# Performance work log

Measured on AMD Instinct MI355X. Metric: run time of the kernel, lower is better.

The kernel has to match this reference:

```python
"""Hybrid decoder layer: parallel gated branches (stick-breaking attention, RWKV-7 time mixing, memory cross-attention) + SwiGLU FFN.

Inputs:  x (BATCH, SEQ, D_MODEL) float32, mem (BATCH, N_MEM, D_MODEL) float32, per-layer parameters stacked on a leading DEPTH axis.
Output:  (BATCH, SEQ, D_MODEL) float32.

Per layer:
  xn = RMSNorm(h)
  P  = xn @ W_in     (single combined projection; columns partitioned into
                      [SB q,k,v | RWKV r,k,v,w_down,a_down,g_down | memory q | 3 branch gates])
  u_sb  = StickBreaking(q,k,v) @ W_sb_o          (strictly causal, QK-norm, no positional encoding)
  u_rw  = RWKV7(token-shifted RWKV columns) @ W_rw_o   (data-dependent decay, delta-rule state)
  u_mem = CrossAttn(q, RMSNorm(mem)) @ W_mem_o   (4 heads, QK-norm, softmax over 256 memory tokens)
  h  = h + (sig(g_sb)*u_sb + sig(g_rw)*u_rw + sig(g_mem)*u_mem) @ W_out
  h  = h + SwiGLU(RMSNorm(h))
"""
import jax, jax.numpy as jnp
from jax import lax

D_MODEL = 4096
BATCH = 1
SEQ = 8192
DEPTH = 1

N_MEM = 256
MEM_HEADS = 4
MEM_WIDTH = D_MODEL // 4
MEM_HEAD_DIM = MEM_WIDTH // MEM_HEADS
SB_HEAD_DIM = 128
SB_WIDTH = 3 * D_MODEL // 8
SB_HEADS = SB_WIDTH // SB_HEAD_DIM
SB_BLOCK = 128
RW_HEAD_DIM = 64
RW_WIDTH = 3 * D_MODEL // 8
RW_HEADS = RW_WIDTH // RW_HEAD_DIM
RW_DECAY_LORA = 128
RW_ICLR_LORA = 128
RW_GATE_LORA = 480
RW_SEG = 3 * RW_WIDTH + RW_DECAY_LORA + RW_ICLR_LORA + RW_GATE_LORA
RW_SPLITS = [RW_WIDTH, 2 * RW_WIDTH, 3 * RW_WIDTH,
             3 * RW_WIDTH + RW_DECAY_LORA,
             3 * RW_WIDTH + RW_DECAY_LORA + RW_ICLR_LORA]
RW_GN_EPS = 64e-5
N_BRANCHES = 3
IN_SPLITS = [SB_WIDTH, 2 * SB_WIDTH, 3 * SB_WIDTH,
             3 * SB_WIDTH + RW_SEG,
             3 * SB_WIDTH + RW_SEG + MEM_WIDTH]
IN_COLS = 3 * SB_WIDTH + RW_SEG + MEM_WIDTH + N_BRANCHES * D_MODEL
D_FF = -(-8 * D_MODEL // (3 * 256)) * 256
RMS_EPS = 1e-6


def rms_norm(x, g, eps=RMS_EPS):
    xf = x.astype(jnp.float32)
    y = xf * lax.rsqrt(jnp.mean(xf * xf, axis=-1, keepdims=True) + eps)
    return (y * g.astype(jnp.float32)).astype(x.dtype)


def token_shift(c, mix):
    prev = jnp.pad(c, ((0, 0), (1, 0), (0, 0)))[:, :-1]
    return c + (prev - c) * mix


def stick_breaking_attention(q, k, v):
    B, T, H, hd = q.shape
    nb = T // SB_BLOCK
    scale = hd ** -0.5
    qb = jnp.moveaxis(q.reshape(B, nb, SB_BLOCK, H, hd), 1, 0)
    kf = k.astype(jnp.float32)
    vf = v.astype(jnp.float32)
    key_pos = jnp.arange(T)

    def block(args):
        q_blk, i = args
        z = jnp.einsum('bqhd,bkhd->bhqk', q_blk.astype(jnp.float32), kf) * scale
        q_pos = i * SB_BLOCK + jnp.arange(SB_BLOCK)
        causal = key_pos[None, :] < q_pos[:, None]
        sp = jnp.where(causal, jax.nn.softplus(z), 0.0)
        tail = lax.cumsum(sp, axis=3, reverse=True)
        weights = jnp.exp(jnp.where(causal, z - tail, -jnp.inf))
        return jnp.einsum('bhqk,bkhd->bqhd', weights, vf)

    ob = lax.map(block, (qb, jnp.arange(nb)))
    return jnp.moveaxis(ob, 0, 1).reshape(B, T, H, hd).astype(q.dtype)


def rwkv7_time_mix(seg, mix, w0, w_up, a0, a_up, g_up, k_k, k_a, r_k, ln_g, ln_b):
    dt = seg.dtype
    seg = token_shift(seg, mix).astype(jnp.float32)
    r, k, v, wd, ad, gd = jnp.split(seg, RW_SPLITS, axis=-1)
    B, T, _ = r.shape
    f32 = lambda t: t.astype(jnp.float32)
    w_log = -jax.nn.softplus(-(f32(w0) + jnp.tanh(wd) @ f32(w_up))) - 0.5
    decay = jnp.exp(-jnp.exp(w_log))
    a = jax.nn.sigmoid(f32(a0) + ad @ f32(a_up))
    g = jax.nn.sigmoid(gd) @ f32(g_up)
    heads = lambda t: t.reshape(B, T, RW_HEADS, RW_HEAD_DIM)
    kk = heads(k * f32(k_k))
    kk = kk / jnp.maximum(jnp.sqrt(jnp.sum(kk * kk, axis=-1, keepdims=True)), 1e-12)
    k = k * (1.0 + (a - 1.0) * f32(k_a))
    r, k, v, a, decay = heads(r), heads(k), heads(v), heads(a), heads(decay)

    def step(S, inp):
        r_t, w_t, k_t, v_t, kk_t, a_t = inp
        sa = jnp.einsum('bhvk,bhk->bhv', S, -kk_t)
        S = (S * w_t[:, :, None, :]
             + jnp.einsum('bhv,bhk->bhvk', sa, kk_t * a_t)
             + jnp.einsum('bhv,bhk->bhvk', v_t, k_t))
        y_t = jnp.einsum('bhvk,bhk->bhv', S, r_t)
        return S, y_t

    tm = lambda t: jnp.moveaxis(t, 1, 0)
    S0 = jnp.zeros((B, RW_HEADS, RW_HEAD_DIM, RW_HEAD_DIM), jnp.float32)
    _, y = lax.scan(step, S0, (tm(r), tm(decay), tm(k), tm(v), tm(kk), tm(a)))
    y = jnp.moveaxis(y, 0, 1)
    mu = jnp.mean(y, axis=-1, keepdims=True)
    var = jnp.mean(jnp.square(y - mu), axis=-1, keepdims=True)
    y = ((y - mu) * lax.rsqrt(var + RW_GN_EPS)).reshape(B, T, RW_WIDTH) * f32(ln_g) + f32(ln_b)
    bonus = jnp.sum(r * k * f32(r_k), axis=-1, keepdims=True) * v
    y = y + bonus.reshape(B, T, RW_WIDTH)
    return (y * g).astype(dt)


def memory_cross_attention(q, mem_n, w_kv, q_g, k_g):
    B, T, _ = q.shape
    M = mem_n.shape[1]
    mk, mv = jnp.split(mem_n @ w_kv, 2, axis=-1)
    q = rms_norm(q.reshape(B, T, MEM_HEADS, MEM_HEAD_DIM), q_g)
    mk = rms_norm(mk.reshape(B, M, MEM_HEADS, MEM_HEAD_DIM), k_g)
    mv = mv.reshape(B, M, MEM_HEADS, MEM_HEAD_DIM)
    s = jnp.einsum('bthd,bmhd->bhtm', q.astype(jnp.float32), mk.astype(jnp.float32)) * MEM_HEAD_DIM ** -0.5
    p = jax.nn.softmax(s, axis=-1)
    o = jnp.einsum('bhtm,bmhd->bthd', p, mv.astype(jnp.float32))
    return o.reshape(B, T, MEM_WIDTH).astype(q.dtype)


def setup_inputs(seed: int = 0) -> dict:
    key = jax.random.key(seed)
    ks = iter(jax.random.split(key, 32))
    L = DEPTH
    f = jnp.float32

    def nrm(shape, fan_in):
        return jax.random.normal(next(ks), shape, f) * fan_in ** -0.5

    def gain(shape):
        return 1.0 + 0.02 * jax.random.normal(next(ks), shape, f)

    def small(shape, s):
        return s * jax.random.normal(next(ks), shape, f)

    return {
        "x": jax.random.normal(next(ks), (BATCH, SEQ, D_MODEL), f),
        "mem": jax.random.normal(next(ks), (BATCH, N_MEM, D_MODEL), f),
        "attn_norm_g": gain((L, D_MODEL)),
        "mem_norm_g": gain((L, D_MODEL)),
        "w_in": nrm((L, D_MODEL, IN_COLS), D_MODEL),
        "sb_q_norm_g": gain((L, SB_HEAD_DIM)),
        "sb_k_norm_g": gain((L, SB_HEAD_DIM)),
        "rw_mix": jax.random.uniform(next(ks), (L, RW_SEG), f),
        "rw_w0": jax.random.uniform(next(ks), (L, RW_WIDTH), f, minval=-6.0, maxval=-1.0),
        "rw_w_up": nrm((L, RW_DECAY_LORA, RW_WIDTH), RW_DECAY_LORA),
        "rw_a0": small((L, RW_WIDTH), 0.1),
        "rw_a_up": nrm((L, RW_ICLR_LORA, RW_WIDTH), RW_ICLR_LORA),
        "rw_g_up": nrm((L, RW_GATE_LORA, RW_WIDTH), RW_GATE_LORA),
        "rw_k_k": 0.85 + small((L, RW_WIDTH), 0.02),
        "rw_k_a": gain((L, RW_WIDTH)),
        "rw_r_k": small((L, RW_HEADS, RW_HEAD_DIM), 0.1),
        "rw_ln_g": gain((L, RW_WIDTH)),
        "rw_ln_b": small((L, RW_WIDTH), 0.02),
        "mem_w_kv": nrm((L, D_MODEL, 2 * MEM_WIDTH), D_MODEL),
        "mem_q_norm_g": gain((L, MEM_HEAD_DIM)),
        "mem_k_norm_g": gain((L, MEM_HEAD_DIM)),
        "w_sb_o": nrm((L, SB_WIDTH, D_MODEL), SB_WIDTH),
        "w_rw_o": nrm((L, RW_WIDTH, D_MODEL), RW_WIDTH),
        "w_mem_o": nrm((L, MEM_WIDTH, D_MODEL), MEM_WIDTH),
        "w_out": nrm((L, D_MODEL, D_MODEL), D_MODEL),
        "ffn_norm_g": gain((L, D_MODEL)),
        "w_gate": nrm((L, D_MODEL, D_FF), D_MODEL),
        "w_up": nrm((L, D_MODEL, D_FF), D_MODEL),
        "w_down": nrm((L, D_FF, D_MODEL), D_FF),
    }


def reference(x, mem, attn_norm_g, mem_norm_g, w_in, sb_q_norm_g, sb_k_norm_g,
              rw_mix, rw_w0, rw_w_up, rw_a0, rw_a_up, rw_g_up, rw_k_k, rw_k_a,
              rw_r_k, rw_ln_g, rw_ln_b, mem_w_kv, mem_q_norm_g, mem_k_norm_g,
              w_sb_o, w_rw_o, w_mem_o, w_out, ffn_norm_g, w_gate, w_up, w_down):
    B, T, _ = x.shape
    h = x
    for l in range(DEPTH):
        xn = rms_norm(h, attn_norm_g[l])
        p = xn @ w_in[l]
        sb_q, sb_k, sb_v, rw_seg, mem_q, gates = jnp.split(p, IN_SPLITS, axis=-1)

        sb_heads = lambda t: t.reshape(B, T, SB_HEADS, SB_HEAD_DIM)
        q = rms_norm(sb_heads(sb_q), sb_q_norm_g[l])
        k = rms_norm(sb_heads(sb_k), sb_k_norm_g[l])
        o_sb = stick_breaking_attention(q, k, sb_heads(sb_v)).reshape(B, T, SB_WIDTH)
        u_sb = o_sb @ w_sb_o[l]

        o_rw = rwkv7_time_mix(rw_seg, rw_mix[l], rw_w0[l], rw_w_up[l], rw_a0[l], rw_a_up[l],
                              rw_g_up[l], rw_k_k[l], rw_k_a[l], rw_r_k[l], rw_ln_g[l], rw_ln_b[l])
        u_rw = o_rw @ w_rw_o[l]

        mem_n = rms_norm(mem, mem_norm_g[l])
        o_mem = memory_cross_attention(mem_q, mem_n, mem_w_kv[l], mem_q_norm_g[l], mem_k_norm_g[l])
        u_mem = o_mem @ w_mem_o[l]

        g_sb, g_rw, g_mem = jnp.split(jax.nn.sigmoid(gates), N_BRANCHES, axis=-1)
        merged = g_sb * u_sb + g_rw * u_rw + g_mem * u_mem
        h = h + merged @ w_out[l]

        hn = rms_norm(h, ffn_norm_g[l])
        h = h + (jax.nn.silu(hn @ w_gate[l]) * (hn @ w_up[l])) @ w_down[l]
    return h
```

## Files before the change

kernel.hip:

```cpp
#include <hip/hip_runtime.h>
#include <cstdio>
#include <cstdint>

#ifndef MK_PER_PHASE
#define MK_PER_PHASE 0
#endif

constexpr int T = 8192, D = 4096, NMEM = 256;
constexpr int SBW = 1536, RWW = 1536, MEMW = 1024, RWSEG = 5344, DFF = 11008;
constexpr int NIN_ORIG = 23264, NINP = 23296;
constexpr int PQ = 0, PK = 1536, PV = 3072, PRW = 4608, PMQ = 9984, PG = 11008;
constexpr float RMS_EPS = 1e-6f, GN_EPS = 64e-5f;

constexpr size_t MiB = 1u << 20;
constexpr size_t WS_CTL = 0, CTL_ZERO_BYTES = 256 * 1024;
constexpr size_t WS_WIN_T = 1 * MiB;
constexpr size_t WS_WCAT_T = WS_WIN_T + 182 * MiB;
constexpr size_t WS_WOUT_T = WS_WCAT_T + 32 * MiB;
constexpr size_t WS_WKV_T = WS_WOUT_T + 32 * MiB;
constexpr size_t WS_LBWA = WS_WKV_T + 16 * MiB;
constexpr size_t WS_LBG = WS_LBWA + 2 * MiB;
constexpr size_t WS_XN = WS_LBG + 2 * MiB;
constexpr size_t WS_MEMN = WS_XN + 64 * MiB;
constexpr size_t WS_P = WS_MEMN + 2 * MiB;
// ... 26 lines not shown
constexpr size_t WS_MERGED = WS_R;
constexpr size_t WS_H1 = WS_LATE;
constexpr size_t WS_ACT = WS_P;
static_assert(WS_H1 + 128 * MiB <= WS_EARLY_END && WS_WD_T + 86 * MiB <= WS_R + 4 * RSZ, "H1 / W_down copy homes");
static_assert(WS_END <= 1454ull * MiB, "workspace map exceeds the guaranteed 4x largest tensor");

constexpr int CW_TMO = 0, CW_CODE = 1, CW_BAR = 4096, CW_Q1 = 32768, CW_Q2 = 32768 + 64;

constexpr int RING_BYTES = 131072, LDSCTL_OFF = 159744, MISC_OFF = LDSCTL_OFF + 320, LDS_BYTES = 163840;
constexpr int NWAVES = 8;

#define GAS __attribute__((address_space(1)))
#define LAS __attribute__((address_space(3)))
typedef unsigned short bf16;
typedef unsigned v4u __attribute__((ext_vector_type(4)));
typedef unsigned v2u __attribute__((ext_vector_type(2)));
typedef float f32x4 __attribute__((ext_vector_type(4)));
typedef float f32x2 __attribute__((ext_vector_type(2)));
typedef float f32x16 __attribute__((ext_vector_type(16)));
typedef short bf16x8 __attribute__((ext_vector_type(8)));
typedef short s16x4 __attribute__((ext_vector_type(4)));
typedef GAS unsigned gu32;

__device__ __forceinline__ unsigned f2bf(float f) { unsigned u = __builtin_bit_cast(unsigned, f); return (u + 0x7fffu + ((u >> 16) & 1u)) >> 16; }
__device__ __forceinline__ unsigned pk2(float lo, float hi) { return f2bf(lo) | (f2bf(hi) << 16); }
__device__ __forceinline__ float bflo(unsigned w) { return __builtin_bit_cast(float, w << 16); }
__device__ __forceinline__ float bfhi(unsigned w) { return __builtin_bit_cast(float, w & 0xffff0000u); }
__device__ __forceinline__ float fexp(float x) { return __builtin_amdgcn_exp2f(x * 1.44269504088896f); }
__device__ __forceinline__ float flog(float x) { return __builtin_amdgcn_logf(x) * 0.693147180559945f; }
__device__ __forceinline__ float frcp(float x) { return __builtin_amdgcn_rcpf(x); }
__device__ __forceinline__ float sigmoidf_(float x) { return frcp(1.0f + fexp(-x)); }
__device__ __forceinline__ float softplusf_(float x) { return fmaxf(x, 0.f) + flog(1.0f + fexp(-fabsf(x))); }
__device__ __forceinline__ float wave_sum(float v) {
#pragma unroll
    for (int o = 1; o < 64; o <<= 1) v += __shfl_xor(v, o);
    return v;
}
__device__ __forceinline__ float dpp_f(float x, const int ctrl_sel) {
    return x;
}
#define DPP_ADD(x, ctrl) ((x) + __builtin_bit_cast(float, __builtin_amdgcn_update_dpp(0, __builtin_bit_cast(int, (x)), (ctrl), 0xF, 0xF, true)))
#define DPP_MAX(x, ctrl) fmaxf((x), __builtin_bit_cast(float, __builtin_amdgcn_update_dpp(0, __builtin_bit_cast(int, (x)), (ctrl), 0xF, 0xF, true)))
__device__ __forceinline__ float quad_bcast(float x, int g) {
    const int xi = __builtin_bit_cast(int, x);
    switch (g) {
        case 0: return __builtin_bit_cast(float, __builtin_amdgcn_update_dpp(0, xi, 0x00, 0xF, 0xF, true));
        case 1: return __builtin_bit_cast(float, __builtin_amdgcn_update_dpp(0, xi, 0x55, 0xF, 0xF, true));
        case 2: return __builtin_bit_cast(float, __builtin_amdgcn_update_dpp(0, xi, 0xAA, 0xF, 0xF, true));
// ... 441 lines not shown
    gu32* ctl = (gu32*)(ws + WS_CTL);
    for (int u = threadIdx.x; u < (LDS_BYTES - LDSCTL_OFF) / 4; u += NWAVES * 64) ((LAS unsigned*)(lds + LDSCTL_OFF))[u] = 0u;
#define PHASE_IDS() int tid = threadIdx.x; asm volatile("" : "+v"(tid)); const int lane = tid & 63, wave = __builtin_amdgcn_readfirstlane(tid >> 6), gw = bx * NWAVES + wave; (void)lane; (void)gw
    __syncthreads();
#if MK_PER_PHASE
    XcdBarrier bar; bar.bar = (unsigned*)(ctl + CW_BAR); bar.x = 0; bar.st = nullptr;
#define GRID_BAR() do { } while (0)
#else
    XcdBarrier bar = xcd_barrier_post((unsigned*)(ctl + CW_BAR), MISC + 8);
#define GRID_BAR() xcd_barrier(bar)
#endif
    const int lo = args.ph_lo, hi = args.ph_hi;
#define IN(k) (lo <= (k) && (k) < hi)
#define BOTH(k) (IN(k) && IN((k) + 1))

    bf16* WIN_T = (bf16*)(ws + WS_WIN_T); bf16* WCAT_T = (bf16*)(ws + WS_WCAT_T); bf16* WOUT_T = (bf16*)(ws + WS_WOUT_T); bf16* WKV_T = (bf16*)(ws + WS_WKV_T);
    bf16* LBWA = (bf16*)(ws + WS_LBWA); bf16* LBG = (bf16*)(ws + WS_LBG); bf16* XN = (bf16*)(ws + WS_XN); bf16* MEMN = (bf16*)(ws + WS_MEMN); bf16* P = (bf16*)(ws + WS_P);
    float* R_R = (float*)(ws + WS_R); float* R_W = (float*)(ws + WS_R + RSZ); float* R_KP = (float*)(ws + WS_R + 2 * RSZ); float* R_V = (float*)(ws + WS_R + 3 * RSZ);
    float* R_KK = (float*)(ws + WS_R + 4 * RSZ); float* R_NB = (float*)(ws + WS_R + 5 * RSZ);
    bf16* GB = (bf16*)(ws + WS_G); float* Y = (float*)(ws + WS_Y); bf16* OCAT = (bf16*)(ws + WS_OCAT);
    bf16* QN = (bf16*)(ws + WS_QN); bf16* KN = (bf16*)(ws + WS_KN); bf16* VT = (bf16*)(ws + WS_VT); bf16* MQN = (bf16*)(ws + WS_MQN);
    bf16* MKRAW = (bf16*)(ws + WS_MKRAW); bf16* MKN = (bf16*)(ws + WS_MKN); bf16* MVT = (bf16*)(ws + WS_MVT);
    float* SM = (float*)(ws + WS_SM); bf16* PM = (bf16*)(ws + WS_PM); bf16* LA1 = (bf16*)(ws + WS_LA1); bf16* LA2 = (bf16*)(ws + WS_LA2);
    float* S0ALL = R_R;     float* BONUS = (float*)(ws + WS_BONUS);
    float* PHIT = (float*)(ws + WS_PHIT); float* PCT = (float*)(ws + WS_PCT); float* SLOCT = (float*)(ws + WS_SLOCT);
    bf16* WGU_T = (bf16*)(ws + WS_WGU_T); bf16* WD_T = (bf16*)(ws + WS_WD_T); bf16* MERGED = (bf16*)(ws + WS_MERGED); float* H1 = (float*)(ws + WS_H1); bf16* ACT = (bf16*)(ws + WS_ACT);

#define Q1_ITEMS (24 * 128 + 24 * 128 + 16 * 128 + 64 * 128 + 172 * 128)
#define Q1_BODY { int r = qi; LAS float* scr = (LAS float*)(lds + wave * 16384); \
        if (r < 24 * 128) transpose_item(args.in[I_WSBO], 4096, WCAT_T, 4096, 0, 0, 0, scr, r, lane); \
        else if ((r -= 24 * 128) < 24 * 128) transpose_item(args.in[I_WRWO], 4096, WCAT_T, 4096, 1536, 0, 0, scr, r, lane); \
        else if ((r -= 24 * 128) < 16 * 128) transpose_item(args.in[I_WMEMO], 4096, WCAT_T, 4096, 3072, 0, 0, scr, r, lane); \
        else if ((r -= 16 * 128) < 64 * 128) transpose_item(args.in[I_WOUT], 4096, WOUT_T, 4096, 0, 0, 0, scr, r, lane); \
        else { r -= 64 * 128; transpose_item(args.in[I_WDOWN], 4096, WD_T, DFF, 0, 0, 0, scr, r, lane); } }
#define Q2_ITEMS (2 * 64 * 344)
#define Q2_BODY { int r = qi; LAS float* scr2 = (LAS float*)(lds + wave * 16384); \
        if (r < 64 * 344) transpose_item(args.in[I_WGATE], DFF, WGU_T, 4096, 0, 2, 0, scr2, r, lane); \
        else transpose_item(args.in[I_WUP], DFF, WGU_T, 4096, 0, 3, 0, scr2, r - 64 * 344, lane); }
    if (IN(0)) {
        PHASE_IDS();
        LAS float* scr = (LAS float*)(lds + wave * 16384);
        constexpr int I_IN = 64 * 727, I_KV = 64 * 64;
        constexpr int NITEMS = I_IN + I_KV;
        for (int it = gw; it < NITEMS; it += NGW) {
            int r = it;
            if (r < I_IN) { transpose_item(args.in[I_WIN], NIN_ORIG, WIN_T, 4096, 0, 1, 0, scr, r, lane); continue; } r -= I_IN;
            transpose_item(args.in[I_MEMWKV], 2048, WKV_T, 4096, 0, 0, 0, scr, r, lane);
        }
// ... 131 lines not shown
          pg8::gemm_phase(lds, 256, 256, S, E); }
        { pg8::SchedPlain S; S.to.init(32, 6); S.G = G; S.c = (bx + G - 64) % G; S.nt = nt8; S.A0 = (const char*)LA2; S.B0 = (const char*)LBG; S.sA = 256 * 512 * 2; S.sB = 256 * 512 * 2;
          pg8::EpiBf16 E{GB, 1536, 0, 0};
          pg8::gemm_phase(lds, 512, 512, S, E); }
        { pg8::SchedHeads S; S.G = G; S.c = (bx + G - 128) % G; S.nunits = 128; S.nt = nt4; S.A0 = (const char*)MQN; S.B0 = (const char*)MKN; S.sA = 256 * 1024 * 2; S.hA = 512; S.hB = 512;
          pg8::EpiScoreF32 E{SM};
          pg8::gemm_phase(lds, 1024, 1024, S, E); }
        if (BOTH(3)) GRID_BAR();
    }

    if (IN(4)) {
        PHASE_IDS();
        constexpr int RP = 260, SLOT = 64 * RP, NP = 272;
        constexpr int S_AT = 0, S_BT = SLOT, S_KT = 2 * SLOT, S_RT = 3 * SLOT, S_NABT = 4 * SLOT, S_NAK = S_NABT + 64 * NP, S_MBR = S_NAK + SLOT, S_MKR = S_MBR + SLOT, S_SEG = S_MKR + SLOT, S_GC = S_SEG + 2048;
        static_assert(S_GC + 256 <= LDSCTL_OFF, "chunk-prep LDS map");
        constexpr int HP = 144, HSL = 64 * HP, H_AT = S_NABT, H_BT = H_AT + HSL, H_KT = H_BT + HSL, H_RT = H_KT + HSL;
        static_assert(H_RT + HSL <= S_SEG, "bf16 operand copies inside the Gram output slots");
        constexpr int H_PSIT = S_GC + 256, H_QCT = H_PSIT + HSL;
        static_assert(H_QCT + HSL <= LDSCTL_OFF, "chunk-prep LDS map (bf16 step-F operands)");
        const int l31 = lane & 31, lh = lane >> 5;
        float nwv[8], nkrv[8], nav[8], nrv[8], nvv[8];
        unsigned short pr_[9], pk_[9], pv_[9];
        float cmr, cmk, cmv, ckk, cka, crk;
#define S1_FETCH(it_) do { const int t0_ = ((it_) & 127) * 64 + 8 * wave, hc_ = ((it_) >> 7) * 64 + lane; const size_t gb_ = (size_t)t0_ * 1536 + hc_; \
            cmr = args.in[I_RWMIX][hc_]; cmk = args.in[I_RWMIX][1536 + hc_]; cmv = args.in[I_RWMIX][3072 + hc_]; ckk = args.in[I_RWKK][hc_]; cka = args.in[I_RWKA][hc_]; crk = args.in[I_RWRK][hc_]; \
            _Pragma("unroll") for (int i = 0; i < 8; ++i) { const size_t o_ = gb_ + (size_t)i * 1536; nwv[i] = R_W[o_]; nav[i] = R_NB[o_]; } \
            const bf16* pb_ = P + (size_t)t0_ * NINP + PRW + hc_; \
            _Pragma("unroll") for (int i = 0; i < 9; ++i) { const bool ok_ = (t0_ + i) > 0; const bf16* pp_ = pb_ + (ptrdiff_t)(i - 1) * NINP; \
                pr_[i] = ok_ ? pp_[0] : (unsigned short)0; pk_[i] = ok_ ? pp_[1536] : (unsigned short)0; pv_[i] = ok_ ? pp_[3072] : (unsigned short)0; } } while (0)
#define S1_SHIFT() do { const float mr_ = cmr, mk_ = cmk, mv_ = cmv; \
            _Pragma("unroll") for (int i = 0; i < 8; ++i) { const float cr_ = bflo(pr_[i + 1]), ck_ = bflo(pk_[i + 1]), cv_ = bflo(pv_[i + 1]); \
                nrv[i] = cr_ + (bflo(pr_[i]) - cr_) * mr_; nkrv[i] = ck_ + (bflo(pk_[i]) - ck_) * mk_; nvv[i] = cv_ + (bflo(pv_[i]) - cv_) * mv_; } } while (0)
#define S1_MAP(u_) ((((u_) % 24) << 7) + (u_) / 24)
        if (bx < 24 * 128) S1_FETCH(S1_MAP(bx));
        for (int unit = bx; unit < 24 * 128; unit += G) {
            const int item = S1_MAP(unit);
            const int head = item >> 7, chunk = item & 127;
            unsigned vvp[4];
            {
                S1_SHIFT();
                float nkkv[8], nnbv[8], nkpv[8];
                { const float kkc = ckk, kac = cka;
#pragma unroll
                  for (int i = 0; i < 8; ++i) { const float kq = nkrv[i] * kkc; const float ss = wave_sum_u(kq * kq);
                      const float kn = kq * (1.0f / fmaxf(sqrtf(ss), 1e-12f)); nkkv[i] = kn; nnbv[i] = -(kn * nav[i]); nkpv[i] = nkrv[i] * (1.0f + (nav[i] - 1.0f) * kac); } }
                float g[8]; g[0] = nwv[0];
#pragma unroll
                for (int i = 1; i < 8; ++i) g[i] = g[i - 1] * nwv[i];
                *(LAS float*)(lds + S_SEG + (wave * 64 + lane) * 4) = g[7];
                __syncthreads();
                float pre = 1.0f;
#pragma unroll
                for (int w2 = 0; w2 < 7; ++w2) { const float gw2 = *(LAS const float*)(lds + S_SEG + (w2 * 64 + lane) * 4); pre *= (w2 < wave) ? gw2 : 1.0f; }
                float avs[8];
#pragma unroll
                for (int i = 0; i < 8; ++i) { const float gt = pre * g[i], gp = (i == 0) ? pre : pre * g[i - 1], inv = 1.0f / gt; const int o = (8 * wave + i) * RP + lane * 4;
                    const float av = nkkv[i] * gp, bv = nnbv[i] * inv, kv = nkpv[i] * inv, rvv = nrv[i] * gt;
                    avs[i] = av; *(LAS float*)(lds + S_BT + o) = bv; *(LAS float*)(lds + S_KT + o) = kv; *(LAS float*)(lds + S_RT + o) = rvv;
                    const int ob = (8 * wave + i) * HP + lane * 2;
                    *(LAS unsigned short*)(lds + H_AT + ob) = (unsigned short)f2bf(av); *(LAS unsigned short*)(lds + H_BT + ob) = (unsigned short)f2bf(bv);
                    *(LAS unsigned short*)(lds + H_KT + ob) = (unsigned short)f2bf(kv); *(LAS unsigned short*)(lds + H_RT + ob) = (unsigned short)f2bf(rvv); }
                *(LAS v4u*)(lds + S_AT + lane * HP + wave * 16) = (v4u){pk2(avs[0], avs[1]), pk2(avs[2], avs[3]), pk2(avs[4], avs[5]), pk2(avs[6], avs[7])};
                vvp[0] = pk2(nvv[0], nvv[1]); vvp[1] = pk2(nvv[2], nvv[3]); vvp[2] = pk2(nvv[4], nvv[5]); vvp[3] = pk2(nvv[6], nvv[7]);
                if (wave == 7) *(LAS float*)(lds + S_GC + lane * 4) = pre * g[7];
                { const float rkl = crk;
#pragma unroll
                  for (int i = 0; i < 8; ++i) { const float bsum = wave_sum_u(nrv[i] * nkpv[i] * rkl); if (lane == 0) BONUS[(size_t)(chunk * 64 + 8 * wave + i) * 24 + head] = bsum; } }
                if (unit + G < 24 * 128) S1_FETCH(S1_MAP(unit + G));
                __syncthreads();
            }
            {
                const int Ls = (wave >> 2) ? H_KT : H_BT, Rs = ((wave >> 1) & 1) ? H_RT : H_AT, hm = wave & 1, which = wave >> 1;
                LAS const unsigned char* Lp = lds + Ls + (32 * hm + l31) * HP + lh * 16;
                LAS const unsigned char* Rp = lds + Rs + l31 * HP + lh * 16;
                f32x16 acc0, acc1;
#pragma unroll
                for (int r = 0; r < 16; ++r) { acc0[r] = 0.f; acc1[r] = 0.f; }
#pragma unroll
                for (int ks = 0; ks < 4; ++ks) { const bf16x8 a = *(LAS const bf16x8*)(Lp + ks * 32), b0 = *(LAS const bf16x8*)(Rp + ks * 32), b1 = *(LAS const bf16x8*)(Rp + 32 * HP + ks * 32);
                    acc0 = __builtin_amdgcn_mfma_f32_32x32x16_bf16(a, b0, acc0, 0, 0, 0); acc1 = __builtin_amdgcn_mfma_f32_32x32x16_bf16(a, b1, acc1, 0, 0, 0); }
                __syncthreads();
                const bool strict = (which == 0) || (which == 2);
#pragma unroll
                for (int nt = 0; nt < 2; ++nt)
#pragma unroll
                    for (int r = 0; r < 16; ++r) { const int j = 32 * hm + (r & 3) + 8 * (r >> 2) + 4 * lh, t = 32 * nt + l31; float val = nt ? acc1[r] : acc0[r];
                        const bool keep = strict ? (j < t) : (j <= t); val = keep ? val : 0.f;
                        int off;
                        if (which == 0) off = S_NABT + t * NP + ((j & 3) * 16 + (j >> 2)) * 4;
                        else off = (which == 1 ? S_MBR : S_MKR) + j * RP + t * 4;
                        if (which == 2) *(LAS unsigned short*)(lds + S_NAK + j * HP + t * 2) = (unsigned short)f2bf(val);
                        else *(LAS float*)(lds + off) = val; }
                __syncthreads();
            }
            {
                const int ci = lane >> 2, g = lane & 3, c = 16 * (wave & 3) + ci; const int slot = (wave < 4) ? S_MBR : S_BT;
                float xr[16];
#pragma unroll
                for (int q = 0; q < 16; ++q) xr[q] = *(LAS const float*)(lds + slot + (4 * q + g) * RP + c * 4);
                __syncthreads();
                f32x4 ca[4], cb[4], cc[4];
#define S1_CF(t_, dst_) do { if ((t_) >= 1) { _Pragma("unroll") for (int qg = 0; qg < 4; ++qg) if (4 * qg < ((t_) >> 2) + 1) dst_[qg] = *(LAS const f32x4*)(lds + S_NABT + (t_) * NP + (g * 16 + 4 * qg) * 4); } } while (0)
#define S1_STEP(t_, cur_, nxt_) do { S1_CF((t_) - 2, nxt_); __builtin_amdgcn_sched_barrier(0); \
                    const float xt = quad_bcast(xr[(t_) >> 2], (t_) & 3);     \
                    _Pragma("unroll") for (int qg = 0; qg < 4; ++qg) { _Pragma("unroll") for (int e = 0; e < 4; ++e) if (4 * qg + e < ((t_) >> 2) + 1) xr[4 * qg + e] = fmaf(cur_[qg][e], xt, xr[4 * qg + e]); } \
                    __builtin_amdgcn_sched_barrier(0); } while (0)
                S1_CF(63, ca); S1_CF(62, cb);
#pragma unroll
                for (int tb = 63; tb >= 1; tb -= 3) { S1_STEP(tb, ca, cc); S1_STEP(tb - 1, cb, ca); S1_STEP(tb - 2, cc, cb); }
#pragma unroll
                for (int q = 0; q < 16; ++q) *(LAS unsigned short*)(lds + slot + c * HP + (4 * q + g) * 2) = (unsigned short)f2bf(xr[q]);
                __syncthreads();
            }
            {
                const int which = wave >> 2, hm = (wave >> 1) & 1, ch = wave & 1; const int Xs = ch ? S_BT : S_MBR;
                LAS const unsigned char* Ap = lds + (which ? S_NAK : S_AT) + (32 * hm + l31) * HP + lh * 16;
                LAS const unsigned char* Bp = lds + Xs + l31 * HP + lh * 16;
                f32x16 acc0, acc1;
                int l31e = l31, lhe = lh; asm volatile("" : "+v"(l31e), "+v"(lhe));
#pragma unroll
                for (int nt = 0; nt < 2; ++nt)
#pragma unroll
                    for (int r = 0; r < 16; ++r) { const int m = 32 * hm + (r & 3) + 8 * (r >> 2) + 4 * lhe, n = 32 * nt + l31e; float iv;
                        if (which == 0) iv = ch ? ((m == n) ? 1.0f : 0.0f) : *(LAS const float*)(lds + S_RT + n * RP + m * 4);
                        else iv = *(LAS const float*)(lds + (ch ? S_KT : S_MKR) + m * RP + n * 4);
                        if (nt) acc1[r] = iv; else acc0[r] = iv; }
#pragma unroll
                for (int ks = 0; ks < 4; ++ks) { const bf16x8 a = *(LAS const bf16x8*)(Ap + ks * 32), b0 = *(LAS const bf16x8*)(Bp + ks * 32), b1 = *(LAS const bf16x8*)(Bp + 32 * HP + ks * 32);
                    acc0 = __builtin_amdgcn_mfma_f32_32x32x16_bf16(a, b0, acc0, 0, 0, 0); acc1 = __builtin_amdgcn_mfma_f32_32x32x16_bf16(a, b1, acc1, 0, 0, 0); }
#pragma unroll
                for (int nt = 0; nt < 2; ++nt) { const int n = 32 * nt + l31; const float gcn = ch ? *(LAS const float*)(lds + S_GC + n * 4) : 1.0f;
                    if (which == 0) { float* dst = (ch ? PCT : PHIT) + ((size_t)item * 64 + n) * 64 + 32 * hm + 4 * lh;
#pragma unroll
                        for (int i = 0; i < 4; ++i) { f32x4 o;
#pragma unroll
                            for (int e = 0; e < 4; ++e) o[e] = (nt ? acc1[4 * i + e] : acc0[4 * i + e]) * gcn;
                            *(GAS f32x4*)(dst + 8 * i) = o; } }
                    else {
#pragma unroll
                        for (int i = 0; i < 4; ++i) { const int j0 = 32 * hm + 8 * i + 4 * lh; float o[4];
#pragma unroll
                            for (int e = 0; e < 4; ++e) o[e] = (nt ? acc1[4 * i + e] : acc0[4 * i + e]) * gcn;
                            *(LAS v2u*)(lds + (ch ? H_QCT : H_PSIT) + n * HP + j0 * 2) = (v2u){pk2(o[0], o[1]), pk2(o[2], o[3])}; } } }
                *(LAS v4u*)(lds + S_NABT + lane * HP + wave * 16) = (v4u){vvp[0], vvp[1], vvp[2], vvp[3]};
                __syncthreads();
            }
            {
                const int hm = wave >> 2, ct = wave & 3, nt = ct & 1; const int Bs = (ct < 2) ? H_PSIT : H_QCT;
                LAS const unsigned char* Ap = lds + S_NABT + (32 * hm + l31) * HP + lh * 16;
                LAS const unsigned char* Bp = lds + Bs + (32 * nt + l31) * HP + lh * 16;
                f32x16 acc;
#pragma unroll
                for (int r = 0; r < 16; ++r) acc[r] = 0.f;
#pragma unroll
                for (int ks = 0; ks < 4; ++ks) acc = __builtin_amdgcn_mfma_f32_32x32x16_bf16(*(LAS const bf16x8*)(Ap + ks * 32), *(LAS const bf16x8*)(Bp + ks * 32), acc, 0, 0, 0);
                const int n = 32 * nt + l31;
                float* dst = (ct < 2) ? (Y + (size_t)(chunk * 64 + n) * 1536 + head * 64 + 32 * hm + 4 * lh) : (SLOCT + ((size_t)item * 64 + n) * 64 + 32 * hm + 4 * lh);
#pragma unroll
                for (int i = 0; i < 4; ++i) *(GAS f32x4*)(dst + 8 * i) = (f32x4){acc[4 * i], acc[4 * i + 1], acc[4 * i + 2], acc[4 * i + 3]};
                __syncthreads();
// ... 25 lines not shown
            const int head = 3 * (bx & 7) + (bx >> 5), rb = (bx >> 3) & 3, gk = lane >> 4, j = lane & 15, n0 = 16 * (wave & 3);
            constexpr int SP = 272, SBUF = 16 * SP;
            for (int i = tid; i < 2 * SBUF / 4; i += 512) *(LAS float*)(lds + i * 4) = 0.f;
            __syncthreads();
            int cur = 0;
            if (wave < 4) {
                const float* bsrc = PCT + ((size_t)head * 128 * 64 + n0 + j) * 64 + 16 * gk;
                const float* xsrc = SLOCT + ((size_t)head * 128 * 64 + n0 + j) * 64 + 16 * rb + 4 * gk;
                f32x4 bqs[3][4], xqs[3];
#define S2_LOAD(set, cc) do { const int cl_ = (cc) < 127 ? (cc) : 127; _Pragma("unroll") for (int q4 = 0; q4 < 4; ++q4) bqs[set][q4] = *(const GAS f32x4*)(bsrc + (size_t)cl_ * 4096 + 4 * q4); \
                    xqs[set] = *(const GAS f32x4*)(xsrc + (size_t)cl_ * 4096); } while (0)
#define S2_STEP(set, cc) do { f32x4 a4[4]; _Pragma("unroll") for (int q4 = 0; q4 < 4; ++q4) a4[q4] = *(LAS const f32x4*)(lds + cur * SBUF + j * SP + (16 * gk + 4 * q4) * 4); \
                    f32x4 acc[4]; _Pragma("unroll") for (int e = 0; e < 4; ++e) acc[e] = (f32x4){0.f, 0.f, 0.f, 0.f}; \
                    _Pragma("unroll") for (int q4 = 0; q4 < 4; ++q4) _Pragma("unroll") for (int e = 0; e < 4; ++e) acc[e] = __builtin_amdgcn_mfma_f32_16x16x4f32(a4[q4][e], bqs[set][q4][e], acc[e], 0, 0, 0); \
                    const f32x4 sum = (acc[0] + acc[1]) + (acc[2] + acc[3]) + xqs[set]; \
                    _Pragma("unroll") for (int r = 0; r < 4; ++r) *(LAS float*)(lds + (cur ^ 1) * SBUF + (4 * gk + r) * SP + (n0 + j) * 4) = sum[r]; \
                    S2_LOAD(set, (cc) + 3); __syncthreads(); cur ^= 1; } while (0)
                S2_LOAD(0, 0); S2_LOAD(1, 1); S2_LOAD(2, 2);
                for (int c = 0; c < 126; c += 3) { S2_STEP(0, c); S2_STEP(1, c + 1); S2_STEP(2, c + 2); } S2_STEP(0, 126); S2_STEP(1, 127);
#undef S2_LOAD
#undef S2_STEP
            } else {
                const int srow = 4 * (wave - 4) + (lane >> 4), sk = 4 * (lane & 15);
                float* dst = S0ALL + ((size_t)head * 128 * 64 + 16 * rb + srow) * 64 + sk;
                for (int c = 0; c < 128; ++c) { const f32x4 sv = *(LAS const f32x4*)(lds + cur * SBUF + srow * SP + sk * 4); *(GAS f32x4*)(dst + (size_t)c * 4096) = sv; __syncthreads(); cur ^= 1; }
            }
        }
        {
            const int GA = G - NSCAN, ca = bx - NSCAN;
            float thr;
            {
                const float* gq = args.in[I_SBQG]; const float* gk = args.in[I_SBKG];
                float mq = fmaxf(fabsf(gq[lane]), fabsf(gq[lane + 64])), mk = fmaxf(fabsf(gk[lane]), fabsf(gk[lane + 64]));
#pragma unroll
                for (int o = 1; o < 64; o <<= 1) { mq = fmaxf(mq, __shfl_xor(mq, o)); mk = fmaxf(mk, __shfl_xor(mk, o)); }
                thr = (11.3137085f * 1.02f * mq * mk + 104.0f) * 1.4426950408889634f;
            }
            constexpr int KPITCH = 272, VPITCH = 136, KBUF = 64 * KPITCH, VBUF = 128 * VPITCH, VOFF = 2 * KBUF, FLAGOFF = VOFF + 2 * VBUF, UQOFF = FLAGOFF + 64;
            const int hh = lane >> 5, l31 = lane & 31;
            __syncthreads();
            for (;;) {
                if (tid == 0) *(LAS int*)(lds + UQOFF) = (int)__hip_atomic_fetch_add((unsigned*)(ctl + CW_Q2), 1u, __ATOMIC_RELAXED, __HIP_MEMORY_SCOPE_AGENT);
                __syncthreads();
                const int uidx = *(LAS const int*)(lds + UQOFF);
                if (uidx >= 12 * 32) break;
                const int head = uidx % 12, qb = 31 - uidx / 12;
                const int q0 = qb * 256 + wave * 32, qi = q0 + l31;
                bf16x8 qf[8];
// ... 76 lines not shown
#undef SB_LOAD
#undef SB_STORE
                bf16* op = OCAT + (size_t)qi * 4096 + head * 128 + 4 * hh;
#pragma unroll
                for (int c = 0; c < 4; ++c)
#pragma unroll
                    for (int i = 0; i < 4; ++i) *(GAS v2u*)(op + 32 * c + 8 * i) = (v2u){pk2(o[c][4 * i], o[c][4 * i + 1]), pk2(o[c][4 * i + 2], o[c][4 * i + 3])};
                __syncthreads();
            }
            if (bx >= NSCAN) { int nt4 = 4; asm volatile("" : "+s"(nt4)); pg8::SchedHeads S; S.G = GA; S.c = ca; S.nunits = 128; S.nt = nt4; S.A0 = (const char*)PM; S.B0 = (const char*)MVT; S.sA = 256 * 1024 * 2; S.hA = 512; S.hB = 256 * 1024 * 2;
              pg8::EpiBf16 E{OCAT, 4096, 3072, 256};
              pg8::gemm_phase(lds, 1024, 1024, S, E); }
        }
        if (BOTH(4)) GRID_BAR();
    }

    if (IN(6)) {
        PHASE_IDS();
        {
            const float* lng = args.in[I_RWLNG]; const float* lnb = args.in[I_RWLNB];
            const int l31 = lane & 31, lh = lane >> 5, sub = wave >> 2, mt = (wave >> 1) & 1, nt = wave & 1;
            LAS float* xch = (LAS float*)lds;
            for (int it0 = 2 * bx; it0 < 24 * 128; it0 += 2 * G) {
                const int item = it0 + sub, head = item >> 7, chunk = item & 127;
                const int tq = 32 * nt + l31; const size_t trow = (size_t)(chunk * 64 + tq);
                const float* ap = S0ALL + ((size_t)item * 64 + 32 * mt + l31) * 64 + 8 * lh;
                const float* bp = PHIT + ((size_t)item * 64 + tq) * 64 + 8 * lh;
                f32x4 af[4][2], bfv[4][2];
#pragma unroll
                for (int ks = 0; ks < 4; ++ks) { af[ks][0] = *(const GAS f32x4*)(ap + 16 * ks); af[ks][1] = *(const GAS f32x4*)(ap + 16 * ks + 4); bfv[ks][0] = *(const GAS f32x4*)(bp + 16 * ks); bfv[ks][1] = *(const GAS f32x4*)(bp + 16 * ks + 4); }
                f32x4 yl[4], vv4[4]; v2u gg[4];
                { const int vc = head * 64 + 32 * mt + 4 * lh; const float* yp = Y + trow * 1536 + vc; const bf16* gp = GB + trow * 1536 + vc;
                  const bf16* pc = P + trow * NINP + PRW + 3072 + vc; const float* mxp = args.in[I_RWMIX] + 3072 + vc;
#pragma unroll
                  for (int i = 0; i < 4; ++i) { yl[i] = *(const GAS f32x4*)(yp + 8 * i); gg[i] = *(const GAS v2u*)(gp + 8 * i);
                      const v2u c2 = *(const GAS v2u*)(pc + 8 * i); v2u p2 = (v2u){0u, 0u}; if (trow > 0) p2 = *(const GAS v2u*)(pc - NINP + 8 * i); const f32x4 mx = *(const GAS f32x4*)(mxp + 8 * i);
                      const float cv4[4] = {bflo(c2.x), bfhi(c2.x), bflo(c2.y), bfhi(c2.y)}, pv4[4] = {bflo(p2.x), bfhi(p2.x), bflo(p2.y), bfhi(p2.y)};
#pragma unroll
                      for (int e = 0; e < 4; ++e) vv4[i][e] = cv4[e] + (pv4[e] - cv4[e]) * mx[e]; } }
                const float bon = BONUS[trow * 24 + head];
                f32x16 acc;
#pragma unroll
                for (int r = 0; r < 16; ++r) acc[r] = 0.f;
#pragma unroll
                for (int ks = 0; ks < 4; ++ks) {
                    const v4u au = (v4u){pk2(af[ks][0].x, af[ks][0].y), pk2(af[ks][0].z, af[ks][0].w), pk2(af[ks][1].x, af[ks][1].y), pk2(af[ks][1].z, af[ks][1].w)};
                    const v4u bu = (v4u){pk2(bfv[ks][0].x, bfv[ks][0].y), pk2(bfv[ks][0].z, bfv[ks][0].w), pk2(bfv[ks][1].x, bfv[ks][1].y), pk2(bfv[ks][1].z, bfv[ks][1].w)};
                    acc = __builtin_amdgcn_mfma_f32_32x32x16_bf16(__builtin_bit_cast(bf16x8, au), __builtin_bit_cast(bf16x8, bu), acc, 0, 0, 0); }
                float yv[16]; float s1 = 0.f, s2 = 0.f;
#pragma unroll
                for (int i = 0; i < 4; ++i)
#pragma unroll
                    for (int e = 0; e < 4; ++e) { const float y = acc[4 * i + e] + yl[i][e]; yv[4 * i + e] = y; s1 += y; s2 += y * y; }
                s1 += __shfl_xor(s1, 32); s2 += __shfl_xor(s2, 32);
                if (lh == 0) { xch[((sub * 2 + mt) * 64 + tq) * 2] = s1; xch[((sub * 2 + mt) * 64 + tq) * 2 + 1] = s2; }
                __syncthreads();
                { const float o1 = xch[((sub * 2 + (mt ^ 1)) * 64 + tq) * 2], o2 = xch[((sub * 2 + (mt ^ 1)) * 64 + tq) * 2 + 1]; s1 += o1; s2 += o2; }
                const float mu = s1 * (1.f / 64.f), var = fmaxf(s2 * (1.f / 64.f) - mu * mu, 0.f), rstd = 1.0f / sqrtf(var + GN_EPS);
                bf16* op = OCAT + trow * 4096 + 1536 + head * 64 + 32 * mt + 4 * lh;
#pragma unroll
                for (int i = 0; i < 4; ++i) { const int vb = head * 64 + 32 * mt + 8 * i + 4 * lh; const f32x4 gv = *(const GAS f32x4*)(lng + vb), bv = *(const GAS f32x4*)(lnb + vb);
                    const float g4[4] = {bflo(gg[i].x), bfhi(gg[i].x), bflo(gg[i].y), bfhi(gg[i].y)}; float o[4];
#pragma unroll
                    for (int e = 0; e < 4; ++e) o[e] = ((yv[4 * i + e] - mu) * rstd * gv[e] + bv[e] + bon * vv4[i][e]) * g4[e];
                    *(GAS v2u*)(op + 8 * i) = (v2u){pk2(o[0], o[1]), pk2(o[2], o[3])}; }
                __syncthreads();
            }
        }
        {
            LAS float* scr = (LAS float*)(lds + wave * 16384);
            for (int qi = gw; qi < Q2_ITEMS; qi += NGW) Q2_BODY;
// ... 70 lines not shown
```

Baseline: 4.285 ms.

## Store RWKV state and phi intermediates as bf16, use hardware bf16 conversion

Several micro-optimizations land together in the RWKV chunk phases. S0ALL and PHIT are now written as bf16 instead of fp32, which halves that traffic, and the final combine loads them straight into the MFMA operands with no repacking. Float-to-bf16 packing now uses the hardware conversion. The change also uses 32-bit byte offsets in the fetch, rsq and rcp intrinsics, batched BONUS stores, Gram epilogues specialized per branch, packed-FMA recurrence steps, and a reordered item mapping in the final phase. The risks are slightly different rounding behavior and possible register-pressure changes.

Result: no change. 4.264 ms, median of 2 (-0.5%).

```diff
diff --git a/kernel.hip b/kernel.hip
--- a/kernel.hip
+++ b/kernel.hip
@@ -72,8 +72,9 @@
 typedef short s16x4 __attribute__((ext_vector_type(4)));
 typedef GAS unsigned gu32;
 
-__device__ __forceinline__ unsigned f2bf(float f) { unsigned u = __builtin_bit_cast(unsigned, f); return (u + 0x7fffu + ((u >> 16) & 1u)) >> 16; }
-__device__ __forceinline__ unsigned pk2(float lo, float hi) { return f2bf(lo) | (f2bf(hi) << 16); }
+typedef __bf16 hwbf16x2 __attribute__((ext_vector_type(2)));
+__device__ __forceinline__ unsigned pk2(float lo, float hi) { const f32x2 v = {lo, hi}; return __builtin_bit_cast(unsigned, __builtin_convertvector(v, hwbf16x2)); }
+__device__ __forceinline__ unsigned f2bf(float f) { return pk2(f, 0.f) & 0xffffu; }
 __device__ __forceinline__ float bflo(unsigned w) { return __builtin_bit_cast(float, w << 16); }
 __device__ __forceinline__ float bfhi(unsigned w) { return __builtin_bit_cast(float, w & 0xffff0000u); }
 __device__ __forceinline__ float fexp(float x) { return __builtin_amdgcn_exp2f(x * 1.44269504088896f); }
@@ -561,8 +562,8 @@
     bf16* QN = (bf16*)(ws + WS_QN); bf16* KN = (bf16*)(ws + WS_KN); bf16* VT = (bf16*)(ws + WS_VT); bf16* MQN = (bf16*)(ws + WS_MQN);
     bf16* MKRAW = (bf16*)(ws + WS_MKRAW); bf16* MKN = (bf16*)(ws + WS_MKN); bf16* MVT = (bf16*)(ws + WS_MVT);
     float* SM = (float*)(ws + WS_SM); bf16* PM = (bf16*)(ws + WS_PM); bf16* LA1 = (bf16*)(ws + WS_LA1); bf16* LA2 = (bf16*)(ws + WS_LA2);
-    float* S0ALL = R_R;     float* BONUS = (float*)(ws + WS_BONUS);
-    float* PHIT = (float*)(ws + WS_PHIT); float* PCT = (float*)(ws + WS_PCT); float* SLOCT = (float*)(ws + WS_SLOCT);
+    bf16* S0ALL = (bf16*)R_R;     float* BONUS = (float*)(ws + WS_BONUS);
+    bf16* PHIT = (bf16*)(ws + WS_PHIT);   float* PCT = (float*)(ws + WS_PCT); float* SLOCT = (float*)(ws + WS_SLOCT);
     bf16* WGU_T = (bf16*)(ws + WS_WGU_T); bf16* WD_T = (bf16*)(ws + WS_WD_T); bf16* MERGED = (bf16*)(ws + WS_MERGED); float* H1 = (float*)(ws + WS_H1); bf16* ACT = (bf16*)(ws + WS_ACT);
 
 #define Q1_ITEMS (24 * 128 + 24 * 128 + 16 * 128 + 64 * 128 + 172 * 128)
@@ -740,12 +741,12 @@
         float nwv[8], nkrv[8], nav[8], nrv[8], nvv[8];
         unsigned short pr_[9], pk_[9], pv_[9];
         float cmr, cmk, cmv, ckk, cka, crk;
-#define S1_FETCH(it_) do { const int t0_ = ((it_) & 127) * 64 + 8 * wave, hc_ = ((it_) >> 7) * 64 + lane; const size_t gb_ = (size_t)t0_ * 1536 + hc_; \
+#define S1_FETCH(it_) do { const int t0_ = ((it_) & 127) * 64 + 8 * wave, hc_ = ((it_) >> 7) * 64 + lane; const unsigned gb_ = (unsigned)(t0_ * 1536 + hc_) * 4u; \
             cmr = args.in[I_RWMIX][hc_]; cmk = args.in[I_RWMIX][1536 + hc_]; cmv = args.in[I_RWMIX][3072 + hc_]; ckk = args.in[I_RWKK][hc_]; cka = args.in[I_RWKA][hc_]; crk = args.in[I_RWRK][hc_]; \
-            _Pragma("unroll") for (int i = 0; i < 8; ++i) { const size_t o_ = gb_ + (size_t)i * 1536; nwv[i] = R_W[o_]; nav[i] = R_NB[o_]; } \
-            const bf16* pb_ = P + (size_t)t0_ * NINP + PRW + hc_; \
-            _Pragma("unroll") for (int i = 0; i < 9; ++i) { const bool ok_ = (t0_ + i) > 0; const bf16* pp_ = pb_ + (ptrdiff_t)(i - 1) * NINP; \
-                pr_[i] = ok_ ? pp_[0] : (unsigned short)0; pk_[i] = ok_ ? pp_[1536] : (unsigned short)0; pv_[i] = ok_ ? pp_[3072] : (unsigned short)0; } } while (0)
+            _Pragma("unroll") for (int i = 0; i < 8; ++i) { const unsigned o_ = gb_ + (unsigned)i * 6144u; nwv[i] = *(const GAS float*)((const GAS char*)R_W + o_); nav[i] = *(const GAS float*)((const GAS char*)R_NB + o_); } \
+            _Pragma("unroll") for (int i = 0; i < 9; ++i) { const int row_ = (t0_ + i - 1) > 0 ? (t0_ + i - 1) : 0; const unsigned po_ = (unsigned)(row_ * NINP + PRW + hc_) * 2u;     \
+                pr_[i] = *(const GAS unsigned short*)((const GAS char*)P + po_); pk_[i] = *(const GAS unsigned short*)((const GAS char*)P + po_ + 3072u); pv_[i] = *(const GAS unsigned short*)((const GAS char*)P + po_ + 6144u); } \
+            if (t0_ == 0) { pr_[0] = 0; pk_[0] = 0; pv_[0] = 0; }     } while (0)
 #define S1_SHIFT() do { const float mr_ = cmr, mk_ = cmk, mv_ = cmv; \
             _Pragma("unroll") for (int i = 0; i < 8; ++i) { const float cr_ = bflo(pr_[i + 1]), ck_ = bflo(pk_[i + 1]), cv_ = bflo(pv_[i + 1]); \
                 nrv[i] = cr_ + (bflo(pr_[i]) - cr_) * mr_; nkrv[i] = ck_ + (bflo(pk_[i]) - ck_) * mk_; nvv[i] = cv_ + (bflo(pv_[i]) - cv_) * mv_; } } while (0)
@@ -761,7 +762,7 @@
                 { const float kkc = ckk, kac = cka;
 #pragma unroll
                   for (int i = 0; i < 8; ++i) { const float kq = nkrv[i] * kkc; const float ss = wave_sum_u(kq * kq);
-                      const float kn = kq * (1.0f / fmaxf(sqrtf(ss), 1e-12f)); nkkv[i] = kn; nnbv[i] = -(kn * nav[i]); nkpv[i] = nkrv[i] * (1.0f + (nav[i] - 1.0f) * kac); } }
+                      const float kn = kq * fminf(__builtin_amdgcn_rsqf(ss), 1e12f);     nkkv[i] = kn; nnbv[i] = -(kn * nav[i]); nkpv[i] = nkrv[i] * (1.0f + (nav[i] - 1.0f) * kac); } }
                 float g[8]; g[0] = nwv[0];
 #pragma unroll
                 for (int i = 1; i < 8; ++i) g[i] = g[i - 1] * nwv[i];
@@ -772,7 +773,7 @@
                 for (int w2 = 0; w2 < 7; ++w2) { const float gw2 = *(LAS const float*)(lds + S_SEG + (w2 * 64 + lane) * 4); pre *= (w2 < wave) ? gw2 : 1.0f; }
                 float avs[8];
 #pragma unroll
-                for (int i = 0; i < 8; ++i) { const float gt = pre * g[i], gp = (i == 0) ? pre : pre * g[i - 1], inv = 1.0f / gt; const int o = (8 * wave + i) * RP + lane * 4;
+                for (int i = 0; i < 8; ++i) { const float gt = pre * g[i], gp = (i == 0) ? pre : pre * g[i - 1], inv = frcp(gt); const int o = (8 * wave + i) * RP + lane * 4;
                     const float av = nkkv[i] * gp, bv = nnbv[i] * inv, kv = nkpv[i] * inv, rvv = nrv[i] * gt;
                     avs[i] = av; *(LAS float*)(lds + S_BT + o) = bv; *(LAS float*)(lds + S_KT + o) = kv; *(LAS float*)(lds + S_RT + o) = rvv;
                     const int ob = (8 * wave + i) * HP + lane * 2;
@@ -782,8 +783,10 @@
                 vvp[0] = pk2(nvv[0], nvv[1]); vvp[1] = pk2(nvv[2], nvv[3]); vvp[2] = pk2(nvv[4], nvv[5]); vvp[3] = pk2(nvv[6], nvv[7]);
                 if (wave == 7) *(LAS float*)(lds + S_GC + lane * 4) = pre * g[7];
                 { const float rkl = crk;
-#pragma unroll
-                  for (int i = 0; i < 8; ++i) { const float bsum = wave_sum_u(nrv[i] * nkpv[i] * rkl); if (lane == 0) BONUS[(size_t)(chunk * 64 + 8 * wave + i) * 24 + head] = bsum; } }
+                  float bsv = 0.f;
+#pragma unroll
+                  for (int i = 0; i < 8; ++i) { const float bsum = wave_sum_u(nrv[i] * nkpv[i] * rkl); bsv = (lane == i) ? bsum : bsv; }
+                  if (lane < 8) BONUS[(size_t)(chunk * 64 + 8 * wave + lane) * 24 + head] = bsv; }
                 if (unit + G < 24 * 128) S1_FETCH(S1_MAP(unit + G));
                 __syncthreads();
             }
@@ -798,36 +801,45 @@
                 for (int ks = 0; ks < 4; ++ks) { const bf16x8 a = *(LAS const bf16x8*)(Lp + ks * 32), b0 = *(LAS const bf16x8*)(Rp + ks * 32), b1 = *(LAS const bf16x8*)(Rp + 32 * HP + ks * 32);
                     acc0 = __builtin_amdgcn_mfma_f32_32x32x16_bf16(a, b0, acc0, 0, 0, 0); acc1 = __builtin_amdgcn_mfma_f32_32x32x16_bf16(a, b1, acc1, 0, 0, 0); }
                 __syncthreads();
-                const bool strict = (which == 0) || (which == 2);
-#pragma unroll
-                for (int nt = 0; nt < 2; ++nt)
-#pragma unroll
-                    for (int r = 0; r < 16; ++r) { const int j = 32 * hm + (r & 3) + 8 * (r >> 2) + 4 * lh, t = 32 * nt + l31; float val = nt ? acc1[r] : acc0[r];
-                        const bool keep = strict ? (j < t) : (j <= t); val = keep ? val : 0.f;
-                        int off;
-                        if (which == 0) off = S_NABT + t * NP + ((j & 3) * 16 + (j >> 2)) * 4;
-                        else off = (which == 1 ? S_MBR : S_MKR) + j * RP + t * 4;
-                        if (which == 2) *(LAS unsigned short*)(lds + S_NAK + j * HP + t * 2) = (unsigned short)f2bf(val);
-                        else *(LAS float*)(lds + off) = val; }
+#define S1_GVAL(strict_) const int j = 32 * hm + (r & 3) + 8 * (r >> 2) + 4 * lh, t = 32 * nt + l31; float val = nt ? acc1[r] : acc0[r]; val = ((strict_) ? (j < t) : (j <= t)) ? val : 0.f
+                if (which == 0) {
+#pragma unroll
+                    for (int nt = 0; nt < 2; ++nt)
+#pragma unroll
+                        for (int r = 0; r < 16; ++r) { S1_GVAL(true); *(LAS float*)(lds + S_NABT + t * NP + ((j & 3) * 16 + (j >> 2)) * 4) = val; }
+                } else if (which == 2) {
+#pragma unroll
+                    for (int nt = 0; nt < 2; ++nt)
+#pragma unroll
+                        for (int r = 0; r < 16; ++r) { S1_GVAL(true); *(LAS unsigned short*)(lds + S_NAK + j * HP + t * 2) = (unsigned short)f2bf(val); }
+                } else {
+                    const int mslot = (which == 1) ? S_MBR : S_MKR;
+#pragma unroll
+                    for (int nt = 0; nt < 2; ++nt)
+#pragma unroll
+                        for (int r = 0; r < 16; ++r) { S1_GVAL(false); *(LAS float*)(lds + mslot + j * RP + t * 4) = val; }
+                }
                 __syncthreads();
             }
             {
                 const int ci = lane >> 2, g = lane & 3, c = 16 * (wave & 3) + ci; const int slot = (wave < 4) ? S_MBR : S_BT;
-                float xr[16];
-#pragma unroll
-                for (int q = 0; q < 16; ++q) xr[q] = *(LAS const float*)(lds + slot + (4 * q + g) * RP + c * 4);
+                f32x2 xr[8];
+#pragma unroll
+                for (int q = 0; q < 16; ++q) xr[q >> 1][q & 1] = *(LAS const float*)(lds + slot + (4 * q + g) * RP + c * 4);
                 __syncthreads();
                 f32x4 ca[4], cb[4], cc[4];
 #define S1_CF(t_, dst_) do { if ((t_) >= 1) { _Pragma("unroll") for (int qg = 0; qg < 4; ++qg) if (4 * qg < ((t_) >> 2) + 1) dst_[qg] = *(LAS const f32x4*)(lds + S_NABT + (t_) * NP + (g * 16 + 4 * qg) * 4); } } while (0)
 #define S1_STEP(t_, cur_, nxt_) do { S1_CF((t_) - 2, nxt_); __builtin_amdgcn_sched_barrier(0); \
-                    const float xt = quad_bcast(xr[(t_) >> 2], (t_) & 3);     \
-                    _Pragma("unroll") for (int qg = 0; qg < 4; ++qg) { _Pragma("unroll") for (int e = 0; e < 4; ++e) if (4 * qg + e < ((t_) >> 2) + 1) xr[4 * qg + e] = fmaf(cur_[qg][e], xt, xr[4 * qg + e]); } \
+                    const float xt = quad_bcast(xr[(t_) >> 3][((t_) >> 2) & 1], (t_) & 3);     \
+                    const f32x2 xt2 = {xt, xt}; \
+                    _Pragma("unroll") for (int qp = 0; qp < 8; ++qp) if (2 * qp < ((t_) >> 2) + 1) { const f32x2 cf2 = {cur_[qp >> 1][2 * (qp & 1)], cur_[qp >> 1][2 * (qp & 1) + 1]}; \
+                        xr[qp] = __builtin_elementwise_fma(cf2, xt2, xr[qp]); }     \
                     __builtin_amdgcn_sched_barrier(0); } while (0)
                 S1_CF(63, ca); S1_CF(62, cb);
 #pragma unroll
                 for (int tb = 63; tb >= 1; tb -= 3) { S1_STEP(tb, ca, cc); S1_STEP(tb - 1, cb, ca); S1_STEP(tb - 2, cc, cb); }
 #pragma unroll
-                for (int q = 0; q < 16; ++q) *(LAS unsigned short*)(lds + slot + c * HP + (4 * q + g) * 2) = (unsigned short)f2bf(xr[q]);
+                for (int q = 0; q < 16; ++q) *(LAS unsigned short*)(lds + slot + c * HP + (4 * q + g) * 2) = (unsigned short)f2bf(xr[q >> 1][q & 1]);
                 __syncthreads();
             }
             {
@@ -836,24 +848,33 @@
                 LAS const unsigned char* Bp = lds + Xs + l31 * HP + lh * 16;
                 f32x16 acc0, acc1;
                 int l31e = l31, lhe = lh; asm volatile("" : "+v"(l31e), "+v"(lhe));
-#pragma unroll
-                for (int nt = 0; nt < 2; ++nt)
-#pragma unroll
-                    for (int r = 0; r < 16; ++r) { const int m = 32 * hm + (r & 3) + 8 * (r >> 2) + 4 * lhe, n = 32 * nt + l31e; float iv;
-                        if (which == 0) iv = ch ? ((m == n) ? 1.0f : 0.0f) : *(LAS const float*)(lds + S_RT + n * RP + m * 4);
-                        else iv = *(LAS const float*)(lds + (ch ? S_KT : S_MKR) + m * RP + n * 4);
-                        if (nt) acc1[r] = iv; else acc0[r] = iv; }
+                {
+                    const int ibase = (which == 0) ? S_RT : (ch ? S_KT : S_MKR), sm = (which == 0) ? 4 : RP, sn = (which == 0) ? RP : 4;
+                    const int tb = ibase + (32 * hm + 4 * lhe) * sm + l31e * sn;
+#pragma unroll
+                    for (int r = 0; r < 16; ++r) { const int om = ((r & 3) + 8 * (r >> 2)) * sm; acc0[r] = *(LAS const float*)(lds + tb + om); acc1[r] = *(LAS const float*)(lds + tb + om + 32 * sn); }
+                    if (which == 0 && ch) {
+#pragma unroll
+                        for (int r = 0; r < 16; ++r) { const int m = 32 * hm + (r & 3) + 8 * (r >> 2) + 4 * lhe; acc0[r] = (m == l31e) ? 1.0f : 0.0f; acc1[r] = (m == 32 + l31e) ? 1.0f : 0.0f; }
+                    }
+                }
 #pragma unroll
                 for (int ks = 0; ks < 4; ++ks) { const bf16x8 a = *(LAS const bf16x8*)(Ap + ks * 32), b0 = *(LAS const bf16x8*)(Bp + ks * 32), b1 = *(LAS const bf16x8*)(Bp + 32 * HP + ks * 32);
                     acc0 = __builtin_amdgcn_mfma_f32_32x32x16_bf16(a, b0, acc0, 0, 0, 0); acc1 = __builtin_amdgcn_mfma_f32_32x32x16_bf16(a, b1, acc1, 0, 0, 0); }
 #pragma unroll
                 for (int nt = 0; nt < 2; ++nt) { const int n = 32 * nt + l31; const float gcn = ch ? *(LAS const float*)(lds + S_GC + n * 4) : 1.0f;
-                    if (which == 0) { float* dst = (ch ? PCT : PHIT) + ((size_t)item * 64 + n) * 64 + 32 * hm + 4 * lh;
-#pragma unroll
-                        for (int i = 0; i < 4; ++i) { f32x4 o;
-#pragma unroll
-                            for (int e = 0; e < 4; ++e) o[e] = (nt ? acc1[4 * i + e] : acc0[4 * i + e]) * gcn;
-                            *(GAS f32x4*)(dst + 8 * i) = o; } }
+                    if (which == 0) { const size_t eo = ((size_t)item * 64 + n) * 64 + 32 * hm + 4 * lh;
+                        if (ch) {
+#pragma unroll
+                            for (int i = 0; i < 4; ++i) { f32x4 o;
+#pragma unroll
+                                for (int e = 0; e < 4; ++e) o[e] = (nt ? acc1[4 * i + e] : acc0[4 * i + e]) * gcn;
+                                *(GAS f32x4*)(PCT + eo + 8 * i) = o; }
+                        } else {
+#pragma unroll
+                            for (int i = 0; i < 4; ++i) { const int q = 4 * i;
+                                *(GAS v2u*)(PHIT + eo + 8 * i) = nt ? (v2u){pk2(acc1[q], acc1[q + 1]), pk2(acc1[q + 2], acc1[q + 3])} : (v2u){pk2(acc0[q], acc0[q + 1]), pk2(acc0[q + 2], acc0[q + 3])}; }
+                        } }
                     else {
 #pragma unroll
                         for (int i = 0; i < 4; ++i) { const int j0 = 32 * hm + 8 * i + 4 * lh; float o[4];
@@ -925,8 +946,8 @@
 #undef S2_STEP
             } else {
                 const int srow = 4 * (wave - 4) + (lane >> 4), sk = 4 * (lane & 15);
-                float* dst = S0ALL + ((size_t)head * 128 * 64 + 16 * rb + srow) * 64 + sk;
-                for (int c = 0; c < 128; ++c) { const f32x4 sv = *(LAS const f32x4*)(lds + cur * SBUF + srow * SP + sk * 4); *(GAS f32x4*)(dst + (size_t)c * 4096) = sv; __syncthreads(); cur ^= 1; }
+                bf16* dst = S0ALL + ((size_t)head * 128 * 64 + 16 * rb + srow) * 64 + sk;
+                for (int c = 0; c < 128; ++c) { const f32x4 sv = *(LAS const f32x4*)(lds + cur * SBUF + srow * SP + sk * 4); *(GAS v2u*)(dst + (size_t)c * 4096) = (v2u){pk2(sv[0], sv[1]), pk2(sv[2], sv[3])}; __syncthreads(); cur ^= 1; }
             }
         }
         {
@@ -1049,13 +1070,13 @@
             const int l31 = lane & 31, lh = lane >> 5, sub = wave >> 2, mt = (wave >> 1) & 1, nt = wave & 1;
             LAS float* xch = (LAS float*)lds;
             for (int it0 = 2 * bx; it0 < 24 * 128; it0 += 2 * G) {
-                const int item = it0 + sub, head = item >> 7, chunk = item & 127;
+                const int unit = it0 + sub, item = ((unit % 24) << 7) + unit / 24, head = item >> 7, chunk = item & 127;
                 const int tq = 32 * nt + l31; const size_t trow = (size_t)(chunk * 64 + tq);
-                const float* ap = S0ALL + ((size_t)item * 64 + 32 * mt + l31) * 64 + 8 * lh;
-                const float* bp = PHIT + ((size_t)item * 64 + tq) * 64 + 8 * lh;
-                f32x4 af[4][2], bfv[4][2];
-#pragma unroll
-                for (int ks = 0; ks < 4; ++ks) { af[ks][0] = *(const GAS f32x4*)(ap + 16 * ks); af[ks][1] = *(const GAS f32x4*)(ap + 16 * ks + 4); bfv[ks][0] = *(const GAS f32x4*)(bp + 16 * ks); bfv[ks][1] = *(const GAS f32x4*)(bp + 16 * ks + 4); }
+                const bf16* ap = S0ALL + ((size_t)item * 64 + 32 * mt + l31) * 64 + 8 * lh;
+                const bf16* bp = PHIT + ((size_t)item * 64 + tq) * 64 + 8 * lh;
+                v4u af[4], bfv[4];
+#pragma unroll
+                for (int ks = 0; ks < 4; ++ks) { af[ks] = *(const GAS v4u*)(ap + 16 * ks); bfv[ks] = *(const GAS v4u*)(bp + 16 * ks); }
                 f32x4 yl[4], vv4[4]; v2u gg[4];
                 { const int vc = head * 64 + 32 * mt + 4 * lh; const float* yp = Y + trow * 1536 + vc; const bf16* gp = GB + trow * 1536 + vc;
                   const bf16* pc = P + trow * NINP + PRW + 3072 + vc; const float* mxp = args.in[I_RWMIX] + 3072 + vc;
@@ -1071,9 +1092,7 @@
                 for (int r = 0; r < 16; ++r) acc[r] = 0.f;
 #pragma unroll
                 for (int ks = 0; ks < 4; ++ks) {
-                    const v4u au = (v4u){pk2(af[ks][0].x, af[ks][0].y), pk2(af[ks][0].z, af[ks][0].w), pk2(af[ks][1].x, af[ks][1].y), pk2(af[ks][1].z, af[ks][1].w)};
-                    const v4u bu = (v4u){pk2(bfv[ks][0].x, bfv[ks][0].y), pk2(bfv[ks][0].z, bfv[ks][0].w), pk2(bfv[ks][1].x, bfv[ks][1].y), pk2(bfv[ks][1].z, bfv[ks][1].w)};
-                    acc = __builtin_amdgcn_mfma_f32_32x32x16_bf16(__builtin_bit_cast(bf16x8, au), __builtin_bit_cast(bf16x8, bu), acc, 0, 0, 0); }
+                    acc = __builtin_amdgcn_mfma_f32_32x32x16_bf16(__builtin_bit_cast(bf16x8, af[ks]), __builtin_bit_cast(bf16x8, bfv[ks]), acc, 0, 0, 0); }
                 float yv[16]; float s1 = 0.f, s2 = 0.f;
 #pragma unroll
                 for (int i = 0; i < 4; ++i)
```
